# Optimization experiments

Measured on AMD Instinct MI355X. Metric: run time of the kernel, lower is better.

## Reference

```python
"""Hybrid streaming-encoder residual block (DEPTH layers), chunk-causal.

Per layer (macaron layout, pre-RMSNorm, plain residual adds):
  h = h + 0.5 * SwiGLU_1(RMSNorm(h))
  h = h + W_out [ ChunkRelAttn(group A) || MultiScalePool(group B) ]   (parallel head groups,
        both fed by ONE combined input projection of RMSNorm(h))
  h = h + CrossAttn(RMSNorm(h), RMSNorm(mem))                          (4 heads, 256 memory tokens)
  h = h + 0.5 * SwiGLU_2(RMSNorm(h))
final RMSNorm.

Inputs:  x (BATCH, SEQ, D_MODEL) float32, mem (BATCH, 256, D_MODEL) float32, plus weights.
Output:  (BATCH, SEQ, D_MODEL).
"""
import jax, jax.numpy as jnp
from jax import lax

D_MODEL = 2048
BATCH = 16
SEQ = 2048
DEPTH = 1

CHUNK = 64
LEFT_CHUNKS = 8
BAND = (LEFT_CHUNKS + 1) * CHUNK

D_MIX = D_MODEL
D_ATTN = D_MIX // 2
ATTN_HEADS = 16
ATTN_HEAD_DIM = D_ATTN // ATTN_HEADS
REL_CLIP = 128
D_POOL = D_MIX - D_ATTN
POOL_WINDOWS = (2, 4, 8, 16)
N_POOL_GROUPS = len(POOL_WINDOWS)
POOL_GROUP_DIM = D_POOL // N_POOL_GROUPS
D_IN = 3 * D_ATTN + D_POOL

N_MEM = 256
CROSS_HEADS = 4
CROSS_HEAD_DIM = 128
D_CROSS = CROSS_HEADS * CROSS_HEAD_DIM

D_FF = ((8 * D_MODEL // 3) + 255) // 256 * 256
FFN_RES_WEIGHT = 0.5
EPS = 1e-6
NEG_INF = -1e30


def rmsnorm(x, g):
    xf = x.astype(jnp.float32)
    y = xf * lax.rsqrt(jnp.mean(xf * xf, axis=-1, keepdims=True) + EPS)
    return (y * g.astype(jnp.float32)).astype(x.dtype)


def swiglu(x, w_gate, w_up, w_down):
    return (jax.nn.silu(x @ w_gate) * (x @ w_up)) @ w_down


def chunk_rel_attention(q, k, v, rel_table):
    """q,k,v: (B, S, H, Dh). Each chunk of CHUNK queries attends to its own chunk and
    the LEFT_CHUNKS previous chunks (a BAND-long key band), plus a per-head learned bias
    indexed by the clipped relative distance (query pos - key pos)."""
    B, S, H, Dh = q.shape
    nc = S // CHUNK
    pad = LEFT_CHUNKS * CHUNK
    kp = jnp.pad(k, ((0, 0), (pad, 0), (0, 0), (0, 0)))
    vp = jnp.pad(v, ((0, 0), (pad, 0), (0, 0), (0, 0)))
    q_band = pad + jnp.arange(CHUNK)
    rel = q_band[:, None] - jnp.arange(BAND)[None, :]
    rel_idx = jnp.clip(rel, -REL_CLIP, REL_CLIP) + REL_CLIP
    bias = rel_table[:, rel_idx].astype(jnp.float32)
    scale = Dh ** -0.5
    qc = q.reshape(B, nc, CHUNK, H, Dh).transpose(1, 0, 2, 3, 4)

    def one_chunk(args):
        c, qb = args
        start = c * CHUNK
        kb = lax.dynamic_slice_in_dim(kp, start, BAND, axis=1)
        vb = lax.dynamic_slice_in_dim(vp, start, BAND, axis=1)
        s = jnp.einsum('bqhd,bkhd->bhqk', qb, kb).astype(jnp.float32) * scale + bias[None]
        valid = (start + jnp.arange(BAND)) >= pad
        s = jnp.where(valid[None, None, None, :], s, NEG_INF)
        p = jax.nn.softmax(s, axis=-1).astype(vb.dtype)
        return jnp.einsum('bhqk,bkhd->bqhd', p, vb)

    out = lax.map(one_chunk, (jnp.arange(nc), qc))
    return out.transpose(1, 0, 2, 3, 4).reshape(B, S, H * Dh)


def multiscale_pool(u, w_pool, pool_scale):
    """u: (B, S, D_POOL) split into N_POOL_GROUPS channel groups; group g takes the
    trailing mean over POOL_WINDOWS[g] frames (cumulative-sum form, fewer frames at the
    start) minus the frame itself, then a per-group linear map and per-channel scale."""
    B, S, _ = u.shape
    uf = u.astype(jnp.float32)
    cs = jnp.concatenate([jnp.zeros((B, 1, D_POOL), jnp.float32), jnp.cumsum(uf, axis=1)], axis=1)
    t = jnp.arange(S)
    diffs = []
    for g, w in enumerate(POOL_WINDOWS):
        lo = jnp.maximum(t + 1 - w, 0)
        count = (t + 1 - lo).astype(jnp.float32)
        csg = cs[..., g * POOL_GROUP_DIM:(g + 1) * POOL_GROUP_DIM]
        mean = (csg[:, 1:] - csg[:, lo]) / count[None, :, None]
        diffs.append(mean - uf[..., g * POOL_GROUP_DIM:(g + 1) * POOL_GROUP_DIM])
    d = jnp.stack(diffs, axis=2).astype(u.dtype)
    y = jnp.einsum('bsgc,gcd->bsgd', d, w_pool).reshape(B, S, D_POOL)
    return y * pool_scale


def memory_cross_attention(h, mem, w_cq, w_ckv, w_co):
    B, S, _ = h.shape
    q = (h @ w_cq).reshape(B, S, CROSS_HEADS, CROSS_HEAD_DIM)
    kv = mem @ w_ckv
    k = kv[..., :D_CROSS].reshape(B, N_MEM, CROSS_HEADS, CROSS_HEAD_DIM)
    v = kv[..., D_CROSS:].reshape(B, N_MEM, CROSS_HEADS, CROSS_HEAD_DIM)
    s = jnp.einsum('bshd,bmhd->bhsm', q, k).astype(jnp.float32) * (CROSS_HEAD_DIM ** -0.5)
    p = jax.nn.softmax(s, axis=-1).astype(v.dtype)
    o = jnp.einsum('bhsm,bmhd->bshd', p, v).reshape(B, S, D_CROSS)
    return o @ w_co


def setup_inputs(seed: int = 0) -> dict:
    key = jax.random.key(seed)
    ks = jax.random.split(key, 24)
    f32 = jnp.float32

    def w(k, shape, fan_in):
        return jax.random.normal(k, shape, f32) * (fan_in ** -0.5)

    def gain(k, shape):
        return 1.0 + 0.05 * jax.random.normal(k, shape, f32)

    L = DEPTH
    return {
        "x": jax.random.normal(ks[0], (BATCH, SEQ, D_MODEL), f32),
        "mem": jax.random.normal(ks[1], (BATCH, N_MEM, D_MODEL), f32),
        "ffn1_norm": gain(ks[2], (L, D_MODEL)),
        "ffn1_w_gate": w(ks[3], (L, D_MODEL, D_FF), D_MODEL),
        "ffn1_w_up": w(ks[4], (L, D_MODEL, D_FF), D_MODEL),
        "ffn1_w_down": w(ks[5], (L, D_FF, D_MODEL), D_FF),
        "mix_norm": gain(ks[6], (L, D_MODEL)),
        "w_in": w(ks[7], (L, D_MODEL, D_IN), D_MODEL),
        "rel_bias": 0.5 * jax.random.normal(ks[8], (L, ATTN_HEADS, 2 * REL_CLIP + 1), f32),
        "w_pool": w(ks[9], (L, N_POOL_GROUPS, POOL_GROUP_DIM, POOL_GROUP_DIM), POOL_GROUP_DIM),
        "pool_scale": gain(ks[10], (L, D_POOL)),
        "w_out": w(ks[11], (L, D_MIX, D_MODEL), D_MIX),
        "cross_norm": gain(ks[12], (L, D_MODEL)),
        "mem_norm": gain(ks[13], (L, D_MODEL)),
        "w_cq": w(ks[14], (L, D_MODEL, D_CROSS), D_MODEL),
        "w_ckv": w(ks[15], (L, D_MODEL, 2 * D_CROSS), D_MODEL),
        "w_co": w(ks[16], (L, D_CROSS, D_MODEL), D_CROSS),
        "ffn2_norm": gain(ks[17], (L, D_MODEL)),
        "ffn2_w_gate": w(ks[18], (L, D_MODEL, D_FF), D_MODEL),
        "ffn2_w_up": w(ks[19], (L, D_MODEL, D_FF), D_MODEL),
        "ffn2_w_down": w(ks[20], (L, D_FF, D_MODEL), D_FF),
        "final_norm": gain(ks[21], (D_MODEL,)),
    }


def reference(x, mem, ffn1_norm, ffn1_w_gate, ffn1_w_up, ffn1_w_down, mix_norm, w_in,
              rel_bias, w_pool, pool_scale, w_out, cross_norm, mem_norm, w_cq, w_ckv, w_co,
              ffn2_norm, ffn2_w_gate, ffn2_w_up, ffn2_w_down, final_norm):
    B, S, _ = x.shape
    h = x
    for l in range(DEPTH):
        h = h + FFN_RES_WEIGHT * swiglu(rmsnorm(h, ffn1_norm[l]), ffn1_w_gate[l], ffn1_w_up[l], ffn1_w_down[l])
        z = rmsnorm(h, mix_norm[l]) @ w_in[l]
        q = z[..., 0 * D_ATTN:1 * D_ATTN].reshape(B, S, ATTN_HEADS, ATTN_HEAD_DIM)
        k = z[..., 1 * D_ATTN:2 * D_ATTN].reshape(B, S, ATTN_HEADS, ATTN_HEAD_DIM)
        v = z[..., 2 * D_ATTN:3 * D_ATTN].reshape(B, S, ATTN_HEADS, ATTN_HEAD_DIM)
        u = z[..., 3 * D_ATTN:]
        y_attn = chunk_rel_attention(q, k, v, rel_bias[l])
        y_pool = multiscale_pool(u, w_pool[l], pool_scale[l])
        h = h + jnp.concatenate([y_attn, y_pool], axis=-1) @ w_out[l]
        h = h + memory_cross_attention(rmsnorm(h, cross_norm[l]), rmsnorm(mem, mem_norm[l]),
                                       w_cq[l], w_ckv[l], w_co[l])
        h = h + FFN_RES_WEIGHT * swiglu(rmsnorm(h, ffn2_norm[l]), ffn2_w_gate[l], ffn2_w_up[l], ffn2_w_down[l])
    return rmsnorm(h, final_norm)
```

## Files before the change

### kernel.hip

```cpp
#include <hip/hip_runtime.h>
#include <hip/hip_cooperative_groups.h>
#include <cstdio>
#include <cstdint>
namespace cg = cooperative_groups;

#define LAS __attribute__((address_space(3)))
typedef unsigned short bf16_t;
typedef short bf16x8 __attribute__((ext_vector_type(8)));
typedef float f32x4 __attribute__((ext_vector_type(4)));
typedef float f32x2 __attribute__((ext_vector_type(2)));
typedef unsigned u32x4 __attribute__((ext_vector_type(4)));
typedef unsigned u32x2 __attribute__((ext_vector_type(2)));

constexpr int BATCH = 16, SEQ = 2048, DM = 2048, MTOK = BATCH * SEQ;
constexpr int DFF = 5632, DIN = 4096, DATT = 1024, DPOOL = 1024, NMEM = 256, DCROSS = 512;
constexpr int NREL = 257;
constexpr float EPS = 1e-6f;
constexpr float LOG2E = 1.4426950408889634f;

constexpr size_t MiB = 1u << 20;
constexpr size_t WS_ROWSS = 0;
constexpr size_t WS_BAR = 896 * 1024, WS_BAR_BYTES = 16384;
constexpr size_t WS_WGU1 = 1 * MiB, WS_WD1 = 45 * MiB, WS_WIN = 67 * MiB, WS_WP = 83 * MiB, WS_WOUT = 84 * MiB, WS_WCQ = 92 * MiB,
                 WS_WCKV = 94 * MiB, WS_WCO = 98 * MiB, WS_WGU2 = 100 * MiB, WS_WD2 = 144 * MiB;
constexpr size_t WS_HB = 166 * MiB;
constexpr size_t WS_ACT = 294 * MiB;
constexpr size_t WS_Z = 294 * MiB;
constexpr size_t WS_VT = 550 * MiB;
constexpr size_t WS_Y = 646 * MiB;
constexpr size_t WS_CQ = 646 * MiB, WS_CO = 678 * MiB;
constexpr size_t WS_DP = 774 * MiB;
constexpr size_t WS_MEMN = 838 * MiB;
constexpr size_t WS_KC = 854 * MiB;
constexpr size_t WS_VCT = 858 * MiB;
constexpr size_t WS_KF = 862 * MiB;
constexpr size_t WS_END = 926 * MiB;

#ifndef REP_G1NULL
#define REP_G1NULL 0
#endif
#ifndef REP_SYNC
#define REP_SYNC 0
#endif
#ifndef REP_G2
#define REP_G2 0
#endif
#ifndef REP_G2NULL
#define REP_G2NULL 0
#endif
#ifndef REP_ATTC
#define REP_ATTC 0
#endif
#ifndef REP_XATT
#define REP_XATT 1
#endif
#ifndef REP_P0
#define REP_P0 1
#endif
#ifndef REP_G1
#define REP_G1 1
#endif
#ifndef REP_ATT
#define REP_ATT 1
#endif
#ifndef REP_G3
#define REP_G3 1
#endif
constexpr int LDS_BYTES = 147456;

__device__ __forceinline__ unsigned cvt_pk_bf16(float lo, float hi) { unsigned r; asm volatile("v_cvt_pk_bf16_f32 %0, %1, %2" : "=v"(r) : "v"(lo), "v"(hi)); return r; }
__device__ __forceinline__ float bf_lo(unsigned w) { return __uint_as_float(w << 16); }
__device__ __forceinline__ float bf_hi(unsigned w) { return __uint_as_float(w & 0xffff0000u); }
__device__ __forceinline__ float wave_sum(float v) {
#pragma unroll
    for (int o = 1; o < 64; o <<= 1) v += __shfl_xor(v, o);
    return v;
}

namespace pg8 {
constexpr int BM = 256, BK = 64, HALF = 128, HTB = HALF * BK * 2, STAGE_BYTES = 8 * HTB, NXCD = 8;
__host__ __device__ __forceinline__ int lds_byte(int r, int c) { const int st = (r >> 4) * 2 + (c >> 5), rr = r & 15, cc = c & 31, ob = rr * 64 + cc * 2; return st * 1024 + (ob ^ (((ob >> 9) & 1) << 5)); }
__host__ __device__ __forceinline__ void stage_rc(int b, int& R, int& C) { const int st = b / 1024, sb = b % 1024, swz = sb ^ (((sb >> 9) & 1) << 5); R = (st >> 1) * 16 + swz / 64; C = (st & 1) * 32 + (swz % 64) / 2; }
__host__ __device__ __forceinline__ int perm32(int rho) { const int n = rho >> 4, i = rho & 15; return 8 * (i >> 2) + 4 * n + (i & 3); }

struct Unit { int pm, pn; };
struct Gemm { const bf16_t* A; const bf16_t* Bt; int lda, ldb, K, a_pn_step; size_t kblkA = 256, kblkB = 256; };

struct StaticOrder {
    int nM, nN, nwg, G, c, WGM, rev;
    __device__ void init(int M, int N, int G_, int c_, int wgm = 8, int rev_ = 0) { nM = M / BM; nN = N / BM; nwg = nM * nN; G = G_; c = c_; WGM = wgm; rev = rev_; }
    __device__ bool next(int i, Unit& u) const {
        const int nr = (nwg + G - 1) / G; if (i >= nr) return false;
        long L = (long)(rev ? nr - 1 - i : i) * G + c;
        if (L >= nwg) { if (!rev) return false; L = (long)(nr - 2 - i) * G + c; if (i + 1 >= nr) return false; }
        int wgid = (int)L; { const int q = nwg / NXCD, r = nwg % NXCD, xcd = wgid % NXCD, off = wgid / NXCD; wgid = (xcd < r ? xcd * (q + 1) : r * (q + 1) + (xcd - r) * q) + off; }
        const int nig = WGM * nN, gid = wgid / nig, fm = gid * WGM, gsz = (nM - fm) < WGM ? (nM - fm) : WGM;
        u.pm = fm + ((wgid % nig) % gsz); u.pn = (wgid % nig) / gsz; return true;
    }
};

template <int FMD> struct EpiBf {
    bf16_t* O; int ldc; int col_off; const float* rowss; const float* colscale; int t_lo, t_hi, t_rows, t_cols; bf16_t* VT; int k_lo, k_hi; bf16_t* KF;
    __device__ __forceinline__ void operator()(const f32x4 (&acc)[2][2][4][2], const Unit& u, int wr, int wc, int fr, int fq) const {
        const int row0 = u.pm * BM + wr * 64 + fr, cl = wc * 32 + 8 * fq;
        const bool tr = (u.pn >= t_lo) && (u.pn < t_hi);
        constexpr bool FM = FMD != 0;
        constexpr int FDH = FM ? FMD : 64, FKS = FDH / 32, FROWS = (FMD == 128) ? NMEM : SEQ, FNH = (FMD == 128) ? 4 : 16, FTPB = FROWS / 64;
        const bool kfm = FM && (u.pn >= k_lo) && (u.pn < k_hi);
        f32x4 cs[2][2]; float rsv[8];
#pragma unroll
        for (int bj = 0; bj < 2; ++bj)
#pragma unroll
            for (int n = 0; n < 2; ++n) cs[bj][n] = colscale ? *(const f32x4*)(colscale + u.pn * BM + bj * HALF + cl + 4 * n) : (f32x4){1.f, 1.f, 1.f, 1.f};
#pragma unroll
        for (int i = 0; i < 8; ++i) rsv[i] = rowss ? rowss[row0 + (i >> 2) * HALF + (i & 3) * 16] : 0.f;
        asm volatile("" ::: "memory");
#pragma unroll
        for (int ai = 0; ai < 2; ++ai)
#pragma unroll
            for (int m = 0; m < 4; ++m) {
                const int row = row0 + ai * HALF + m * 16;
                const float rsc = rowss ? __builtin_amdgcn_rsqf(rsv[ai * 4 + m] * (1.0f / DM) + EPS) : 1.0f;
#pragma unroll
                for (int bj = 0; bj < 2; ++bj) {
                    const f32x4 v0 = acc[ai][bj][m][0] * rsc * cs[bj][0], v1 = acc[ai][bj][m][1] * rsc * cs[bj][1];
                    u32x4 w; w.x = cvt_pk_bf16(v0[0], v0[1]); w.y = cvt_pk_bf16(v0[2], v0[3]); w.z = cvt_pk_bf16(v1[0], v1[1]); w.w = cvt_pk_bf16(v1[2], v1[3]);
                    if (FM && (kfm || tr)) {
                        const int c = (u.pn - (kfm ? k_lo : t_lo)) * BM + bj * HALF + cl, hh = c / FDH, d = c % FDH;
                        const int bb = row / FROWS, s = row % FROWS, tile = s >> 6, k = s & 63;
                        const size_t tbase = ((size_t)((bb * FNH + hh) * FTPB + tile)) * (64 * FDH);
                        if (kfm) {
                            const int kb = k >> 5, r = k & 31, mt = kb * 2 + ((r >> 2) & 1), fra = (r >> 3) * 4 + (r & 3), ks = d >> 5, fqa = (d >> 3) & 3;
                            *(u32x4*)(KF + tbase + ((mt * FKS + ks) * 64 + fqa * 16 + fra) * 8) = w;
                        } else {
                            const int dt = d >> 4, fra0 = d & 15, kb = k >> 5, fqa = (k & 31) >> 3, e8 = k & 7;
                            bf16_t* p = VT + tbase + ((dt * 2 + kb) * 64 + fqa * 16 + fra0) * 8 + e8;
                            p[0] = (bf16_t)(w.x & 0xffffu); p[8] = (bf16_t)(w.x >> 16); p[16] = (bf16_t)(w.y & 0xffffu); p[24] = (bf16_t)(w.y >> 16);
                            p[32] = (bf16_t)(w.z & 0xffffu); p[40] = (bf16_t)(w.z >> 16); p[48] = (bf16_t)(w.w & 0xffffu); p[56] = (bf16_t)(w.w >> 16);
                        }
                    } else if (!tr) { *(u32x4*)(O + (size_t)row * ldc + col_off + u.pn * BM + bj * HALF + cl) = w; }
                    else {
                        const int cv = (u.pn - t_lo) * BM + bj * HALF + cl, b = row / t_rows, s = row - b * t_rows;
                        bf16_t* p = VT + ((size_t)b * t_cols + cv) * t_rows + s;
                        p[0] = (bf16_t)(w.x & 0xffffu); p[(size_t)t_rows] = (bf16_t)(w.x >> 16); p[(size_t)2 * t_rows] = (bf16_t)(w.y & 0xffffu); p[(size_t)3 * t_rows] = (bf16_t)(w.y >> 16);
                        p[(size_t)4 * t_rows] = (bf16_t)(w.z & 0xffffu); p[(size_t)5 * t_rows] = (bf16_t)(w.z >> 16); p[(size_t)6 * t_rows] = (bf16_t)(w.w & 0xffffu); p[(size_t)7 * t_rows] = (bf16_t)(w.w >> 16);
                    }
                }
            }
    }
};
__device__ __forceinline__ float silu_mul(float g, float u) { return g * __builtin_amdgcn_rcpf(1.0f + __expf(-g)) * u; }
struct EpiSwiglu {
    bf16_t* O; int ldc; const float* rowss;
    __device__ __forceinline__ void operator()(const f32x4 (&acc)[2][2][4][2], const Unit& u, int wr, int wc, int fr, int fq) const {
        const int row0 = u.pm * BM + wr * 64 + fr, cl = wc * 32 + 8 * fq;
        float rsv[8];
#pragma unroll
        for (int i = 0; i < 8; ++i) rsv[i] = rowss[row0 + (i >> 2) * HALF + (i & 3) * 16];
        asm volatile("" ::: "memory");
#pragma unroll
        for (int ai = 0; ai < 2; ++ai)
#pragma unroll
            for (int m = 0; m < 4; ++m) {
                const int row = row0 + ai * HALF + m * 16;
                const float rsc = __builtin_amdgcn_rsqf(rsv[ai * 4 + m] * (1.0f / DM) + EPS);
                const f32x4 g0 = acc[ai][0][m][0] * rsc, g1 = acc[ai][0][m][1] * rsc, u0 = acc[ai][1][m][0] * rsc, u1 = acc[ai][1][m][1] * rsc;
                u32x4 w;
                w.x = cvt_pk_bf16(silu_mul(g0[0], u0[0]), silu_mul(g0[1], u0[1])); w.y = cvt_pk_bf16(silu_mul(g0[2], u0[2]), silu_mul(g0[3], u0[3]));
                w.z = cvt_pk_bf16(silu_mul(g1[0], u1[0]), silu_mul(g1[1], u1[1])); w.w = cvt_pk_bf16(silu_mul(g1[2], u1[2]), silu_mul(g1[3], u1[3]));
                *(u32x4*)(O + ((size_t)u.pn * MTOK + row) * HALF + cl) = w;
            }
    }
};
template <bool F32IN> struct EpiRes {
    const float* hin_f; bf16_t* hb; float* rowss_out; float alpha;
    static constexpr int DEPTH = F32IN ? 2 : 4, NV = F32IN ? 4 : 2;
    __device__ __forceinline__ void ld(f32x4 (&hv)[4], size_t off) const {
        if (F32IN) { hv[0] = *(const f32x4*)(hin_f + off); hv[1] = *(const f32x4*)(hin_f + off + 4); hv[2] = *(const f32x4*)(hin_f + off + HALF); hv[3] = *(const f32x4*)(hin_f + off + HALF + 4); }
        else { hv[0] = __builtin_bit_cast(f32x4, *(const u32x4*)(hb + off)); hv[1] = __builtin_bit_cast(f32x4, *(const u32x4*)(hb + off + HALF)); }
    }
    __device__ __forceinline__ void operator()(const f32x4 (&acc)[2][2][4][2], const Unit& u, int wr, int wc, int fr, int fq) const {
        const int row0 = u.pm * BM + wr * 64 + fr, cl = u.pn * BM + wc * 32 + 8 * fq;
        f32x4 hv[DEPTH][4];
#pragma unroll
        for (int gi = 0; gi < DEPTH; ++gi) ld(hv[gi], (size_t)(row0 + (gi >> 2) * HALF + (gi & 3) * 16) * DM + cl);
#pragma unroll
        for (int gi = 0; gi < 8; ++gi) {
            const int ai = gi >> 2, m = gi & 3, cb = gi % DEPTH;
            asm volatile("" ::: "memory");
            const int row = row0 + ai * HALF + m * 16; const size_t off = (size_t)row * DM + cl;
            float ss = 0.f;
            u32x4 wv[2];
#pragma unroll
            for (int bj = 0; bj < 2; ++bj) {
                f32x4 o0, o1;
                if (F32IN) { o0 = hv[cb][2 * bj]; o1 = hv[cb][2 * bj + 1]; }
                else { const u32x4 q = __builtin_bit_cast(u32x4, hv[cb][bj]); o0 = (f32x4){bf_lo(q.x), bf_hi(q.x), bf_lo(q.y), bf_hi(q.y)}; o1 = (f32x4){bf_lo(q.z), bf_hi(q.z), bf_lo(q.w), bf_hi(q.w)}; }
                const f32x4 h0 = o0 + acc[ai][bj][m][0] * alpha, h1 = o1 + acc[ai][bj][m][1] * alpha;
                ss += (h0[0] * h0[0] + h0[1] * h0[1]) + (h0[2] * h0[2] + h0[3] * h0[3]) + (h1[0] * h1[0] + h1[1] * h1[1]) + (h1[2] * h1[2] + h1[3] * h1[3]);
                wv[bj].x = cvt_pk_bf16(h0[0], h0[1]); wv[bj].y = cvt_pk_bf16(h0[2], h0[3]); wv[bj].z = cvt_pk_bf16(h1[0], h1[1]); wv[bj].w = cvt_pk_bf16(h1[2], h1[3]);
            }
            if (gi + DEPTH < 8) ld(hv[cb], (size_t)(row0 + ((gi + DEPTH) >> 2) * HALF + ((gi + DEPTH) & 3) * 16) * DM + cl);
            *(u32x4*)(hb + off) = wv[0]; *(u32x4*)(hb + off + HALF) = wv[1];
            ss += __shfl_xor(ss, 16); ss += __shfl_xor(ss, 32);
            if (rowss_out && fq == 0) __hip_atomic_fetch_add(rowss_out + row, ss, __ATOMIC_RELAXED, __HIP_MEMORY_SCOPE_AGENT);
        }
    }
};

struct EpiNull {
    __device__ __forceinline__ void operator()(const f32x4 (&acc)[2][2][4][2], const Unit& u, int wr, int wc, int fr, int fq) const {
#pragma unroll
        for (int ai = 0; ai < 2; ++ai)
#pragma unroll
            for (int bj = 0; bj < 2; ++bj)
#pragma unroll
                for (int m = 0; m < 4; ++m) asm volatile("" :: "v"(acc[ai][bj][m][0]), "v"(acc[ai][bj][m][1]));
    }
};

template <class Epi, bool ALIGN_EPI = true, int AUX_A = 0>
__device__ __forceinline__ void gemm_phase(LAS unsigned char* lds, const Gemm g, const StaticOrder& S, const Epi& E) {
    int tid_l = threadIdx.x; asm volatile("" : "+v"(tid_l));
    const int tid = tid_l, wid = __builtin_amdgcn_readfirstlane(tid >> 6), lane = tid & 63, wr = wid >> 2, wc = wid & 3, fr = lane & 15, fq = lane >> 4;
    const int K = g.K, nt = K / BK;
    unsigned voffA[2], voffB[2];
#pragma unroll
    for (int i = 0; i < 2; ++i) { int R, C; stage_rc(tid * 16 + i * 8192, R, C); const int Rb = (R & ~31) + perm32(R & 31);
        voffA[i] = (unsigned)(R * g.lda + C) * 2u; voffB[i] = (unsigned)(Rb * g.ldb + C) * 2u; }
    const size_t kstep = (size_t)(BK * 2);
    const size_t hstepA = (size_t)HALF * g.lda * 2, hstepB = (size_t)HALF * g.ldb * 2;
    const size_t tstepA = 2 * hstepA, tstepB = 2 * hstepB;
    const unsigned ldsw = (unsigned)wid * 1024u;
    const int aoff = lds_byte(wr * 64 + fr, fq * 8), boff = lds_byte(wc * 32 + fr, fq * 8);
#define PG8_SA(b, h) (((b) * 2 + (h)) * HTB)
#define PG8_SB(b, h) ((4 + (b) * 2 + (h)) * HTB)
#define PG8_STAGE_X(bufoff, gbase, voff, aux) do { _Pragma("unroll") for (int _i = 0; _i < 2; ++_i) \
        __builtin_amdgcn_global_load_lds((const unsigned*)((const char*)(gbase) + (voff)[_i]), (LAS unsigned*)(lds + (bufoff) + ldsw + _i * 8192), 16, 0, aux); } while (0)
#define PG8_STAGE(bufoff, gbase, voff) PG8_STAGE_X(bufoff, gbase, voff, 0)
#define PG8_LDA(dst, b, h) do { _Pragma("unroll") for (int m = 0; m < 4; ++m) _Pragma("unroll") for (int k = 0; k < 2; ++k) dst[m][k] = *(const LAS bf16x8*)(lds + PG8_SA(b, h) + aoff + m * 2048 + k * 1024); } while (0)
#define PG8_LDB(dst, b, h) do { _Pragma("unroll") for (int n = 0; n < 2; ++n) _Pragma("unroll") for (int k = 0; k < 2; ++k) dst[n][k] = *(const LAS bf16x8*)(lds + PG8_SB(b, h) + boff + n * 2048 + k * 1024); } while (0)
#define PG8_MMA(ai, bj, At, Bt) do { __builtin_amdgcn_s_setprio(1); _Pragma("unroll") for (int m = 0; m < 4; ++m) _Pragma("unroll") for (int n = 0; n < 2; ++n) _Pragma("unroll") for (int k = 0; k < 2; ++k) \
        acc[ai][bj][m][n] = __builtin_amdgcn_mfma_f32_16x16x32_bf16(Bt[n][k], At[m][k], acc[ai][bj][m][n], 0, 0, 0); __builtin_amdgcn_s_setprio(0); } while (0)
#define PG8_WAIT_V(n) asm volatile("s_waitcnt vmcnt(" #n ")" ::: "memory")
#define PG8_WAIT_L(n) asm volatile("s_waitcnt lgkmcnt(" #n ")" ::: "memory")
#define PG8_BAR __builtin_amdgcn_s_barrier()
#define PG8_SCHED __builtin_amdgcn_sched_barrier(0)
    Unit cur, nxt; int ui = 0;
    if (!S.next(0, cur)) return;
    f32x4 acc[2][2][4][2];
#pragma unroll
    for (int a = 0; a < 2; ++a)
#pragma unroll
        for (int b = 0; b < 2; ++b)
#pragma unroll
            for (int m = 0; m < 4; ++m)
#pragma unroll
                for (int n = 0; n < 2; ++n) acc[a][b][m][n] = (f32x4){0.f, 0.f, 0.f, 0.f};
    bf16x8 At[4][2], B0[2][2], B1[2][2];
    const char* cA = (const char*)g.A + (size_t)cur.pm * tstepA + (size_t)cur.pn * g.a_pn_step; const char* cB = (const char*)g.Bt + (size_t)cur.pn * tstepB;
    PG8_STAGE(PG8_SB(0, 0), cB, voffB); PG8_STAGE(PG8_SB(0, 1), cB + hstepB, voffB); PG8_STAGE_X(PG8_SA(0, 0), cA, voffA, AUX_A); PG8_STAGE_X(PG8_SA(0, 1), cA + hstepA, voffA, AUX_A);
    if (wr == 1) PG8_BAR;
    PG8_WAIT_V(2); PG8_BAR;
    PG8_STAGE(PG8_SB(1, 0), cB + kstep, voffB); PG8_STAGE_X(PG8_SA(1, 0), cA + kstep, voffA, AUX_A); PG8_STAGE(PG8_SB(1, 1), cB + hstepB + kstep, voffB);
    PG8_WAIT_V(6); PG8_BAR;
    for (;;) {
        const bool has_next = S.next(ui + 1, nxt);
        const char* nA = has_next ? (const char*)g.A + (size_t)nxt.pm * tstepA + (size_t)nxt.pn * g.a_pn_step : cA; const char* nB = has_next ? (const char*)g.Bt + (size_t)nxt.pn * tstepB : cB;
        for (int t = 0; t < nt; t += 2) {
            const bool last = (t == nt - 2);
            const size_t kbi = (size_t)(t >> 1);
            const char* a1 = cA + kbi * g.kblkA + kstep;
            const char* a2 = last ? nA : cA + (kbi + 1) * g.kblkA; const char* b2 = last ? nB : cB + (kbi + 1) * g.kblkB;
            const char* a3 = a2 + kstep; const char* b3 = b2 + kstep;
            PG8_LDB(B0, 0, 0); PG8_LDB(B1, 0, 1); PG8_SCHED; PG8_LDA(At, 0, 0); PG8_STAGE_X(PG8_SA(1, 1), a1 + hstepA, voffA, AUX_A);
            PG8_WAIT_V(8); PG8_WAIT_L(0); PG8_BAR; PG8_MMA(0, 0, At, B0); PG8_MMA(0, 1, At, B1); PG8_BAR; PG8_SCHED;
            PG8_LDA(At, 0, 1); PG8_STAGE(PG8_SB(0, 0), b2, voffB); PG8_STAGE(PG8_SB(0, 1), b2 + hstepB, voffB); PG8_STAGE_X(PG8_SA(0, 0), a2, voffA, AUX_A);
            PG8_WAIT_V(8); PG8_WAIT_L(0); PG8_BAR; PG8_MMA(1, 0, At, B0); PG8_MMA(1, 1, At, B1); PG8_BAR; PG8_SCHED;
            PG8_LDB(B0, 1, 0); PG8_LDB(B1, 1, 1); PG8_SCHED; PG8_LDA(At, 1, 0); PG8_STAGE_X(PG8_SA(0, 1), a2 + hstepA, voffA, AUX_A);
            PG8_WAIT_V(8); PG8_WAIT_L(0); PG8_BAR; PG8_MMA(0, 0, At, B0); PG8_MMA(0, 1, At, B1); PG8_BAR; PG8_SCHED;
            PG8_LDA(At, 1, 1); PG8_STAGE(PG8_SB(1, 0), b3, voffB); PG8_STAGE(PG8_SB(1, 1), b3 + hstepB, voffB); PG8_STAGE_X(PG8_SA(1, 0), a3, voffA, AUX_A);
            PG8_WAIT_V(8); PG8_WAIT_L(0); PG8_BAR; PG8_MMA(1, 0, At, B0); PG8_MMA(1, 1, At, B1); PG8_BAR; PG8_SCHED;
        }
        if constexpr (ALIGN_EPI) { if (wr == 0) PG8_BAR; }
        E(acc, cur, wr, wc, fr, fq);
        if (!has_next) break;
#pragma unroll
        for (int a = 0; a < 2; ++a)
#pragma unroll
            for (int b = 0; b < 2; ++b)
#pragma unroll
                for (int m = 0; m < 4; ++m)
#pragma unroll
                    for (int n = 0; n < 2; ++n) acc[a][b][m][n] = (f32x4){0.f, 0.f, 0.f, 0.f};
        cur = nxt; cA = nA; cB = nB; ++ui;
        if constexpr (ALIGN_EPI) { if (wr == 1) PG8_BAR; }
    }
    PG8_WAIT_V(0);
    if constexpr (!ALIGN_EPI) { if (wr == 0) PG8_BAR; }
    PG8_BAR;
#undef PG8_SA
#undef PG8_SB
#undef PG8_STAGE
#undef PG8_STAGE_X
#undef PG8_LDA
#undef PG8_LDB
#undef PG8_MMA
#undef PG8_WAIT_V
#undef PG8_WAIT_L
#undef PG8_BAR
#undef PG8_SCHED
}
}

template <int DH, bool BIAS, int NT, bool PF, bool COAL = false, bool VDB = true>
__device__ __forceinline__ void attn_wave32(const bf16_t* __restrict__ Qp, int ldq, const bf16_t* __restrict__ Kp, int ldk, const bf16_t* __restrict__ Vp, int ldv,
                                            bf16_t* __restrict__ Op, int ldo, int ntiles, float sc, const LAS float* tab, int rel_base, int lane) {
    constexpr int KS = DH / 32, DT = DH / 16;
    asm volatile("" : "+v"(lane));
    const int fr = lane & 15, fq = lane >> 4;
    bf16x8 qf[NT][KS];
#pragma unroll
    for (int nt = 0; nt < NT; ++nt)
#pragma unroll
        for (int ks = 0; ks < KS; ++ks) qf[nt][ks] = *(const bf16x8*)(Qp + (size_t)(nt * 16 + fr) * ldq + ks * 32 + fq * 8);
    f32x4 o[DT][NT];
#pragma unroll
    for (int dt = 0; dt < DT; ++dt)
#pragma unroll
        for (int nt = 0; nt < NT; ++nt) o[dt][nt] = (f32x4){0.f, 0.f, 0.f, 0.f};
    float mrun[NT], lrun[NT];
#pragma unroll
    for (int nt = 0; nt < NT; ++nt) { mrun[nt] = -1e30f; lrun[nt] = 0.f; }
    const bf16_t* kbase = Kp + (size_t)(8 * (fr >> 2) + (fr & 3)) * ldk + fq * 8;
    const bf16_t* vbase = Vp + (size_t)fr * ldv + fq * 8;
    bf16x8 kf[4][KS], vfA[DT][2], vfB[DT][2];
#define ATT_LOADK(tt) do { _Pragma("unroll") for (int mt = 0; mt < 4; ++mt) _Pragma("unroll") for (int ks = 0; ks < KS; ++ks) \
        kf[mt][ks] = COAL ? *(const bf16x8*)(Kp + (size_t)(tt) * (64 * DH) + (mt * KS + ks) * 512 + lane * 8) \
                          : *(const bf16x8*)(kbase + (size_t)((tt) * 64 + (mt >> 1) * 32 + 4 * (mt & 1)) * ldk + ks * 32); } while (0)
#define ATT_LOADV(dst, tt) do { _Pragma("unroll") for (int dt = 0; dt < DT; ++dt) _Pragma("unroll") for (int kb = 0; kb < 2; ++kb) \
        dst[dt][kb] = COAL ? *(const bf16x8*)(Vp + (size_t)(tt) * (64 * DH) + (dt * 2 + kb) * 512 + lane * 8) \
                           : *(const bf16x8*)(vbase + (size_t)(dt * 16) * ldv + (tt) * 64 + kb * 32); } while (0)
#define ATT_BODY(t, vcur, vnext) do { \
        const int tn_ = ((t) + 1 < ntiles) ? (t) + 1 : (t); \
        if (PF && VDB) ATT_LOADV(vnext, tn_); else if (PF) ATT_LOADV(vcur, t); else ATT_LOADK(t); \
        f32x4 s[4][NT]; \
        _Pragma("unroll") for (int mt = 0; mt < 4; ++mt) _Pragma("unroll") for (int nt = 0; nt < NT; ++nt) { s[mt][nt] = (f32x4){0.f, 0.f, 0.f, 0.f}; \
            _Pragma("unroll") for (int ks = 0; ks < KS; ++ks) s[mt][nt] = __builtin_amdgcn_mfma_f32_16x16x32_bf16(kf[mt][ks], qf[nt][ks], s[mt][nt], 0, 0, 0); } \
        if (PF) ATT_LOADK(tn_); \
        bf16x8 pf[NT][2]; \
          \
        const LAS float* tb_ = tab + (rel_base - 64 * (t) + fr - 8 * fq + 63 - 39); \
        _Pragma("unroll") for (int nt = 0; nt < NT; ++nt) { \
            float mloc = -1e30f; \
            _Pragma("unroll") for (int mt = 0; mt < 4; ++mt) _Pragma("unroll") for (int j = 0; j < 4; ++j) { \
                float v = s[mt][nt][j] * sc; \
                if (BIAS) v += tb_[39 + nt * 16 - ((mt >> 1) * 32 + 4 * (mt & 1) + j)]; \
                s[mt][nt][j] = v; mloc = fmaxf(mloc, v); } \
            mloc = fmaxf(mloc, __shfl_xor(mloc, 16)); mloc = fmaxf(mloc, __shfl_xor(mloc, 32)); \
            const float mnew = fmaxf(mrun[nt], mloc), alpha = __builtin_amdgcn_exp2f(mrun[nt] - mnew); \
            mrun[nt] = mnew; \
            float ls = 0.f; \
// ... 165 lines not shown
    cg::grid_group grid = cg::this_grid();
    LAS unsigned char* lds = (LAS unsigned char*)lds_raw;
    const int tid = threadIdx.x, lane = tid & 63, wave = __builtin_amdgcn_readfirstlane(tid >> 6);
    const int G = gridDim.x, bx = blockIdx.x;
    const int gw = bx * 8 + wave, NGW = G * 8;
    volatile LAS unsigned* bst = (volatile LAS unsigned*)(lds + 131072 + 64);
    if (tid < 2) bst[tid] = 0u;
    __syncthreads();
    const XcdBarrier xbar = xcd_barrier_post((unsigned*)(P.ws + WS_BAR), bst);
#ifndef WGM_RES
#define WGM_RES 8
#endif
#ifndef REV_DOWN
#define REV_DOWN 1
#endif
#define RUN_GEMM_ON(EPI, gM, gN, gdesc, edesc, G_, c_) do { pg8::StaticOrder S_; S_.init((gM), (gN), (G_), (c_), ((gN) == DM) ? WGM_RES : 8); pg8::gemm_phase<EPI>(lds, (gdesc), S_, (edesc)); } while (0)
#define RUN_GEMM(EPI, gM, gN, gdesc, edesc) RUN_GEMM_ON(EPI, gM, gN, gdesc, edesc, G, bx)
#ifndef AUX_DOWN
#define AUX_DOWN 0
#endif
#define RUN_GEMM_NT(EPI, gM, gN, gdesc, edesc) do { pg8::StaticOrder S_; S_.init((gM), (gN), G, bx, ((gN) == DM) ? WGM_RES : 8, REV_DOWN); pg8::gemm_phase<EPI, true, AUX_DOWN>(lds, (gdesc), S_, (edesc)); } while (0)

    for (int rep_ = 0; rep_ < REP_P0; ++rep_) {
        LAS float* scr = (LAS float*)(lds + wave * 16384);
        for (int it = gw; it < N_EARLY; it += NGW) CONVERT_ITEM(it, lane);
        for (int i = bx * 512 + tid; i < 4 * MTOK; i += G * 512) rowss[MTOK + i] = 0.f;
        for (int m = gw; m < MTOK; m += NGW) {
            const f32x4* xr = (const f32x4*)(P.x + (size_t)m * DM) + lane; u32x2* o8 = (u32x2*)(HB + (size_t)m * DM) + lane; float s = 0.f;
#pragma unroll
            for (int j = 0; j < 8; ++j) { const f32x4 v = xr[64 * j]; s += (v[0] * v[0] + v[1] * v[1]) + (v[2] * v[2] + v[3] * v[3]); u32x2 w; w.x = cvt_pk_bf16(v[0], v[1]); w.y = cvt_pk_bf16(v[2], v[3]); o8[64 * j] = w; }
            s = wave_sum(s); if (lane == 0) rowss[m] = s;
        }
        for (int m = gw; m < BATCH * NMEM; m += NGW) {
            const f32x4* xr = (const f32x4*)(P.mem + (size_t)m * DM) + lane; const f32x4* gr = (const f32x4*)P.mem_norm + lane; u32x2* o8 = (u32x2*)(MEMN + (size_t)m * DM) + lane;
            f32x4 v[8]; float s = 0.f;
#pragma unroll
            for (int j = 0; j < 8; ++j) { v[j] = xr[64 * j]; s += (v[j][0] * v[j][0] + v[j][1] * v[j][1]) + (v[j][2] * v[j][2] + v[j][3] * v[j][3]); }
            const float rs = __builtin_amdgcn_rsqf(wave_sum(s) * (1.0f / DM) + EPS);
#pragma unroll
            for (int j = 0; j < 8; ++j) { const f32x4 gg = gr[64 * j]; const f32x4 y = v[j] * rs * gg; u32x2 w; w.x = cvt_pk_bf16(y[0], y[1]); w.y = cvt_pk_bf16(y[2], y[3]); o8[64 * j] = w; }
        }
    }
    grid.sync();
    for (int rep_ = 0; rep_ < REP_G1; ++rep_)
    RUN_GEMM(pg8::EpiSwiglu, MTOK, 2 * DFF, (pg8::Gemm{HB, Wgu1, DM, DM, DM, 0}), (pg8::EpiSwiglu{ACT, DFF, rowss}));
    for (int rep_ = 0; rep_ < REP_G1NULL; ++rep_)
    RUN_GEMM(pg8::EpiNull, MTOK, 2 * DFF, (pg8::Gemm{HB, Wgu1, DM, DM, DM, 0}), (pg8::EpiNull{}));
    for (int rep_ = 0; rep_ < REP_SYNC; ++rep_) grid.sync();
    xcd_barrier(xbar);
    for (int rep_ = 0; rep_ < REP_G2NULL; ++rep_)
    RUN_GEMM(pg8::EpiNull, MTOK, DM, (pg8::Gemm{ACT, Wd1, 128, 128, DFF, 0, (size_t)0, (size_t)DM * 256}), (pg8::EpiNull{}));
    for (int rep_ = 0; rep_ < REP_G2; ++rep_)
    RUN_GEMM(pg8::EpiRes<true>, MTOK, DM, (pg8::Gemm{ACT, Wd1, 128, 128, DFF, 0, (size_t)MTOK * 256, (size_t)DM * 256}), (pg8::EpiRes<true>{P.x, HB, nullptr, 0.5f}));
    RUN_GEMM_NT(pg8::EpiRes<true>, MTOK, DM, (pg8::Gemm{ACT, Wd1, 128, 128, DFF, 0, (size_t)MTOK * 256, (size_t)DM * 256}), (pg8::EpiRes<true>{P.x, HB, rowss + 1 * MTOK, 0.5f}));
    xcd_barrier(xbar);
    for (int rep_ = 0; rep_ < REP_G3; ++rep_)
    RUN_GEMM(pg8::EpiBf<64>, MTOK, DIN, (pg8::Gemm{HB, Win, DM, DM, DM, 0}), (pg8::EpiBf<64>{Z, DIN, 0, rowss + 1 * MTOK, nullptr, 8, 12, SEQ, DATT, VT, 4, 8, KF}));
    xcd_barrier(xbar);
    for (int rep_ = 0; rep_ < REP_ATT; ++rep_) {
        for (int task = gw; task < (MTOK / 64) * 4; task += NGW) {
            const int gi = task & 3, rt = task >> 2, sub = lane >> 5, cgi = lane & 31, w = 2 << gi;
            const int t0 = rt * 64 + sub * 32, tpos = t0 & (SEQ - 1);
            const bf16_t* up = Z + (size_t)t0 * DIN + 3 * DATT + gi * 256 + cgi * 8;
            bf16_t* dp = DP + (size_t)t0 * DPOOL + gi * 256 + cgi * 8;
            float sum[8];
#pragma unroll
            for (int e = 0; e < 8; ++e) sum[e] = 0.f;
            for (int i = 1; i < w; ++i) if (tpos - i >= 0) { const u32x4 v = *(const u32x4*)(up - (size_t)i * DIN);
                sum[0] += bf_lo(v.x); sum[1] += bf_hi(v.x); sum[2] += bf_lo(v.y); sum[3] += bf_hi(v.y); sum[4] += bf_lo(v.z); sum[5] += bf_hi(v.z); sum[6] += bf_lo(v.w); sum[7] += bf_hi(v.w); }
#pragma nounroll
            for (int r0 = 0; r0 < 32; r0 += 8) {
                u32x4 cv[8], ov[8];
#pragma unroll
                for (int j = 0; j < 8; ++j) cv[j] = *(const u32x4*)(up + (size_t)(r0 + j) * DIN);
#pragma unroll
                for (int j = 0; j < 8; ++j) { const int rr = r0 + j - w + 1; ov[j] = (tpos + rr >= 0) ? *(const u32x4*)(up + (ptrdiff_t)rr * DIN) : (u32x4){0u, 0u, 0u, 0u}; }
#pragma unroll
                for (int j = 0; j < 8; ++j) {
                    const u32x4 v = cv[j], q = ov[j];
                    const float cur[8] = {bf_lo(v.x), bf_hi(v.x), bf_lo(v.y), bf_hi(v.y), bf_lo(v.z), bf_hi(v.z), bf_lo(v.w), bf_hi(v.w)};
                    const float old[8] = {bf_lo(q.x), bf_hi(q.x), bf_lo(q.y), bf_hi(q.y), bf_lo(q.z), bf_hi(q.z), bf_lo(q.w), bf_hi(q.w)};
                    const int have = tpos + r0 + j + 1; const float inv = 1.0f / (float)(have < w ? have : w);
                    float d[8];
#pragma unroll
                    for (int e = 0; e < 8; ++e) { sum[e] += cur[e]; d[e] = sum[e] * inv - cur[e]; sum[e] -= old[e]; }
                    u32x4 o; o.x = cvt_pk_bf16(d[0], d[1]); o.y = cvt_pk_bf16(d[2], d[3]); o.z = cvt_pk_bf16(d[4], d[5]); o.w = cvt_pk_bf16(d[6], d[7]);
                    *(u32x4*)(dp + (size_t)(r0 + j) * DPOOL) = o;
                }
            }
        }
        LAS float* tab = (LAS float*)lds;
        for (int bh = bx; bh < BATCH * 16; bh += G) {
            const int b = bh >> 4, h = bh & 15;
            __syncthreads();
            for (int i = tid; i < 704; i += 512) { int rel = i - 63; rel = rel < -128 ? -128 : (rel > 128 ? 128 : rel); tab[i] = P.rel_bias[h * NREL + rel + 128] * LOG2E; }
            __syncthreads();
            const bool first = (bh == bx);
#pragma nounroll
            for (int stage = 0; stage < 2; ++stage) {
                const bool do_att = first ? ((((wave >> 2) & 1) == stage)) : (stage == 0);
                if (do_att) {
#pragma nounroll
                    for (int i = 0; i < 8; ++i) {
                        const int c = i * 4 + (wave >> 1), half = wave & 1, j0 = c < 8 ? 8 - c : 0, kstart = (c - 8 + j0) * 64;
                        const size_t qrow = (size_t)b * SEQ + c * 64 + half * 32;
                        attn_wave32<64, true, 2, true, true>(Z + qrow * DIN + h * 64, DIN, KF + ((size_t)(b * 16 + h) * SEQ + kstart) * 64, 0,
                                              VT + ((size_t)(b * 16 + h) * SEQ + kstart) * 64, 0, Y + qrow * DM + h * 64, DM, 9 - j0, 0.125f * LOG2E, tab, half * 32 + (8 - j0) * 64, lane);
                    }
                } else if (first) {
                    int ln = threadIdx.x & 63; asm volatile("" : "+v"(ln));
                    LAS float* scr2 = (LAS float*)(lds + 4096 + wave * 8448);
#define scr scr2
#pragma nounroll
                    for (int it = N_EARLY + gw; it < NITEMS; it += NGW) CONVERT_ITEM(it, ln);
#undef scr
                }
            }
        }
        __syncthreads();
    }
    xcd_barrier(xbar);
    if (G >= 128 && bx < 64) {
        RUN_GEMM_ON(pg8::EpiBf<128>, BATCH * NMEM, 2 * DCROSS, (pg8::Gemm{MEMN, Wckv, DM, DM, DM, 0}), (pg8::EpiBf<128>{KC, DCROSS, 0, nullptr, nullptr, 2, 4, NMEM, DCROSS, VCT, 0, 2, KC}), 64, bx);
    } else if (G >= 128) {
        RUN_GEMM_ON(pg8::EpiBf<0>, MTOK, DPOOL, (pg8::Gemm{DP, Wp, DPOOL, 256, 256, 512}), (pg8::EpiBf<0>{Y, DM, DATT, nullptr, P.pool_scale, 0, 0, 1, 1, nullptr, 0, 0, nullptr}), G - 64, bx - 64);
    } else {
        RUN_GEMM(pg8::EpiBf<128>, BATCH * NMEM, 2 * DCROSS, (pg8::Gemm{MEMN, Wckv, DM, DM, DM, 0}), (pg8::EpiBf<128>{KC, DCROSS, 0, nullptr, nullptr, 2, 4, NMEM, DCROSS, VCT, 0, 2, KC}));
        RUN_GEMM(pg8::EpiBf<0>, MTOK, DPOOL, (pg8::Gemm{DP, Wp, DPOOL, 256, 256, 512}), (pg8::EpiBf<0>{Y, DM, DATT, nullptr, P.pool_scale, 0, 0, 1, 1, nullptr, 0, 0, nullptr}));
    }
    xcd_barrier(xbar);
    RUN_GEMM(pg8::EpiRes<false>, MTOK, DM, (pg8::Gemm{Y, Wout, DM, DM, DM, 0}), (pg8::EpiRes<false>{nullptr, HB, rowss + 2 * MTOK, 1.0f}));
    xcd_barrier(xbar);
    RUN_GEMM(pg8::EpiBf<0>, MTOK, DCROSS, (pg8::Gemm{HB, Wcq, DM, DM, DM, 0}), (pg8::EpiBf<0>{CQ, DCROSS, 0, rowss + 2 * MTOK, nullptr, 0, 0, 1, 1, nullptr, 0, 0, nullptr}));
    xcd_barrier(xbar);
    for (int rep_ = 0; rep_ < REP_XATT; ++rep_) {
        for (int it = bx; it < BATCH * 16; it += G) {
            const int b = it >> 4, sub = it & 15;
#pragma nounroll
            for (int r = 0; r < 4; ++r) {
                const int wu = r * 8 + wave, head = wu & 3, qblk = wu >> 2;
                const size_t qrow = (size_t)b * SEQ + sub * 128 + qblk * 16;
#ifndef NO_ATT9
                attn_wave32<128, false, 1, true, true, false>(CQ + qrow * DCROSS + head * 128, DCROSS, KC + (size_t)(b * 4 + head) * NMEM * 128, 0,
                                        VCT + (size_t)(b * 4 + head) * NMEM * 128, 0, CO + qrow * DCROSS + head * 128, DCROSS, 4, 0.08838834764831845f * LOG2E, nullptr, 0, lane);
#endif
            }
        }
    }
    xcd_barrier(xbar);
    RUN_GEMM(pg8::EpiRes<false>, MTOK, DM, (pg8::Gemm{CO, Wco, DCROSS, DCROSS, DCROSS, 0}), (pg8::EpiRes<false>{nullptr, HB, rowss + 3 * MTOK, 1.0f}));
    xcd_barrier(xbar);
    RUN_GEMM(pg8::EpiSwiglu, MTOK, 2 * DFF, (pg8::Gemm{HB, Wgu2, DM, DM, DM, 0}), (pg8::EpiSwiglu{ACT, DFF, rowss + 3 * MTOK}));
    xcd_barrier(xbar);
    RUN_GEMM_NT(pg8::EpiRes<false>, MTOK, DM, (pg8::Gemm{ACT, Wd2, 128, 128, DFF, 0, (size_t)MTOK * 256, (size_t)DM * 256}), (pg8::EpiRes<false>{nullptr, HB, rowss + 4 * MTOK, 0.5f}));
    xcd_barrier(xbar);
    {
        const float* rs4 = rowss + 4 * MTOK;
        for (int m = gw; m < MTOK; m += NGW) {
            const u32x2* hr = (const u32x2*)(HB + (size_t)m * DM) + lane; f32x4* xr = (f32x4*)(P.out + (size_t)m * DM) + lane; const f32x4* gr = (const f32x4*)P.final_norm + lane;
            const float rs = __builtin_amdgcn_rsqf(rs4[m] * (1.0f / DM) + EPS);
#pragma unroll
            for (int j = 0; j < 8; ++j) { const u32x2 q = hr[64 * j]; const f32x4 v = (f32x4){bf_lo(q.x), bf_hi(q.x), bf_lo(q.y), bf_hi(q.y)}; xr[64 * j] = v * rs * gr[64 * j]; }
        }
    }
#undef RUN_GEMM
#undef RUN_GEMM_ON
#undef RUN_GEMM_NT
}

extern "C" void kernel_launch(void* const* d_in, const int* in_sizes, int n_in, void* d_out, int out_size, void* d_ws, size_t ws_size, hipStream_t stream) {
    static int grid_blocks = 0;
    if (grid_blocks == 0) {
        if (n_in != 22 || in_sizes[0] != MTOK * DM || out_size != MTOK * DM || ws_size < WS_END) {
            fprintf(stderr, "kernel_launch: unexpected shapes (n_in %d, in0 %d, out %d, ws %zu)\n", n_in, n_in > 0 ? in_sizes[0] : -1, out_size, ws_size); grid_blocks = -1; return; }
        int dev = 0, cus = 0, per_cu = 0;
        hipGetDevice(&dev);
        hipDeviceGetAttribute(&cus, hipDeviceAttributeMultiprocessorCount, dev);
        if (hipFuncSetAttribute((const void*)fwd_megakernel, hipFuncAttributeMaxDynamicSharedMemorySize, LDS_BYTES) != hipSuccess) { fprintf(stderr, "kernel_launch: hipFuncSetAttribute failed\n"); grid_blocks = -1; return; }
        if (hipOccupancyMaxActiveBlocksPerMultiprocessor(&per_cu, (const void*)fwd_megakernel, 512, LDS_BYTES) != hipSuccess || per_cu < 1) { fprintf(stderr, "kernel_launch: occupancy query gave %d\n", per_cu); per_cu = 1; }
        (void)hipGetLastError();
        grid_blocks = cus * per_cu;
    }
    if (grid_blocks < 0) return;
    Params p{};
    const float* const* in = (const float* const*)d_in;
    p.x = in[0]; p.mem = in[1]; p.ffn1_norm = in[2]; p.ffn1_wg = in[3]; p.ffn1_wu = in[4]; p.ffn1_wd = in[5]; p.mix_norm = in[6]; p.w_in = in[7]; p.rel_bias = in[8];
    p.w_pool = in[9]; p.pool_scale = in[10]; p.w_out = in[11]; p.cross_norm = in[12]; p.mem_norm = in[13]; p.w_cq = in[14]; p.w_ckv = in[15]; p.w_co = in[16];
    p.ffn2_norm = in[17]; p.ffn2_wg = in[18]; p.ffn2_wu = in[19]; p.ffn2_wd = in[20]; p.final_norm = in[21];
    p.out = (float*)d_out; p.ws = (unsigned char*)d_ws;
    if (hipMemsetAsync((char*)d_ws + WS_BAR, 0, WS_BAR_BYTES, stream) != hipSuccess) { fprintf(stderr, "kernel_launch: memset of the barrier words failed\n"); return; }
    void* args[] = {&p};
    hipError_t e = hipLaunchCooperativeKernel((const void*)fwd_megakernel, dim3(grid_blocks), dim3(512), args, LDS_BYTES, stream);
    if (e != hipSuccess) fprintf(stderr, "cooperative launch failed: %s (grid %d)\n", hipGetErrorString(e), grid_blocks);
}
```

Before: 5.390 ms.

## Fuse final RMSNorm into last down-projection epilogue with per-row-block counters

When the grid has 256 blocks, the last FFN down-projection epilogue keeps the residual sum in registers. It accumulates the row sum of squares atomically, then waits on a per-row-block counter until all 8 column tiles have contributed. It then writes the final normalized fp32 output directly. This drops a grid-wide barrier and a separate pass that re-reads HB. In exchange, blocks spin-wait on each other inside the GEMM, which relies on all tiles of a row block being co-resident and adds counter memory in the barrier workspace.

```diff
diff --git a/kernel.hip b/kernel.hip
--- a/kernel.hip
+++ b/kernel.hip
@@ -20,7 +20,7 @@
 
 constexpr size_t MiB = 1u << 20;
 constexpr size_t WS_ROWSS = 0;
-constexpr size_t WS_BAR = 896 * 1024, WS_BAR_BYTES = 16384;
+constexpr size_t WS_BAR = 896 * 1024, WS_BAR_BYTES = 49152, WS_PCNT = WS_BAR + 16384;
 constexpr size_t WS_WGU1 = 1 * MiB, WS_WD1 = 45 * MiB, WS_WIN = 67 * MiB, WS_WP = 83 * MiB, WS_WOUT = 84 * MiB, WS_WCQ = 92 * MiB,
                  WS_WCKV = 94 * MiB, WS_WCO = 98 * MiB, WS_WGU2 = 100 * MiB, WS_WD2 = 144 * MiB;
 constexpr size_t WS_HB = 166 * MiB;
@@ -208,6 +208,56 @@
     }
 };
 
+struct EpiResFinal {
+    bf16_t* hb; float* rowss_out; float alpha; float* out; const float* gain; unsigned* cnt;
+    __device__ __forceinline__ void operator()(f32x4 (&acc)[2][2][4][2], const Unit& u, int wr, int wc, int fr, int fq) const {
+        const int row0 = u.pm * BM + wr * 64 + fr, cl = u.pn * BM + wc * 32 + 8 * fq;
+        u32x4 hv[4][2];
+#pragma unroll
+        for (int gi = 0; gi < 4; ++gi) { const size_t off = (size_t)(row0 + (gi >> 2) * HALF + (gi & 3) * 16) * DM + cl; hv[gi][0] = *(const u32x4*)(hb + off); hv[gi][1] = *(const u32x4*)(hb + off + HALF); }
+#pragma unroll
+        for (int gi = 0; gi < 8; ++gi) {
+            const int ai = gi >> 2, m = gi & 3, cb = gi & 3;
+            asm volatile("" ::: "memory");
+            const int row = row0 + ai * HALF + m * 16;
+            float ss = 0.f;
+#pragma unroll
+            for (int bj = 0; bj < 2; ++bj) {
+                const u32x4 q = hv[cb][bj];
+                const f32x4 h0 = (f32x4){bf_lo(q.x), bf_hi(q.x), bf_lo(q.y), bf_hi(q.y)} + acc[ai][bj][m][0] * alpha, h1 = (f32x4){bf_lo(q.z), bf_hi(q.z), bf_lo(q.w), bf_hi(q.w)} + acc[ai][bj][m][1] * alpha;
+                ss += (h0[0] * h0[0] + h0[1] * h0[1]) + (h0[2] * h0[2] + h0[3] * h0[3]) + (h1[0] * h1[0] + h1[1] * h1[1]) + (h1[2] * h1[2] + h1[3] * h1[3]);
+                acc[ai][bj][m][0] = h0; acc[ai][bj][m][1] = h1;
+            }
+            if (gi + 4 < 8) { const size_t offn = (size_t)(row0 + ((gi + 4) >> 2) * HALF + ((gi + 4) & 3) * 16) * DM + cl; hv[cb][0] = *(const u32x4*)(hb + offn); hv[cb][1] = *(const u32x4*)(hb + offn + HALF); }
+            ss += __shfl_xor(ss, 16); ss += __shfl_xor(ss, 32);
+            if (fq == 0) __hip_atomic_fetch_add(rowss_out + row, ss, __ATOMIC_RELAXED, __HIP_MEMORY_SCOPE_AGENT);
+        }
+        asm volatile("s_waitcnt vmcnt(0)" ::: "memory");
+        __builtin_amdgcn_s_barrier(); asm volatile("" ::: "memory");
+        if (threadIdx.x == 0) {
+            unsigned* c = cnt + 64 * u.pm;
+            __hip_atomic_fetch_add(c, 1u, __ATOMIC_RELAXED, __HIP_MEMORY_SCOPE_AGENT);
+            unsigned sp = 0;
+            while (__hip_atomic_load(c, __ATOMIC_RELAXED, __HIP_MEMORY_SCOPE_AGENT) < 8u) { __builtin_amdgcn_s_sleep(1); if (++sp > (1u << 22)) break; }
+            __builtin_amdgcn_fence(__ATOMIC_ACQUIRE, "agent");
+            asm volatile("s_waitcnt vmcnt(0)" ::: "memory");
+        }
+        __builtin_amdgcn_s_barrier(); asm volatile("" ::: "memory");
+        float rsv[8];
+#pragma unroll
+        for (int i = 0; i < 8; ++i) rsv[i] = __hip_atomic_load(rowss_out + row0 + (i >> 2) * HALF + (i & 3) * 16, __ATOMIC_RELAXED, __HIP_MEMORY_SCOPE_AGENT);
+        f32x4 gv[2][2];
+#pragma unroll
+        for (int bj = 0; bj < 2; ++bj) { gv[bj][0] = *(const f32x4*)(gain + cl + bj * HALF); gv[bj][1] = *(const f32x4*)(gain + cl + bj * HALF + 4); }
+#pragma unroll
+        for (int gi = 0; gi < 8; ++gi) {
+            const int ai = gi >> 2, m = gi & 3; const size_t off = (size_t)(row0 + ai * HALF + m * 16) * DM + cl;
+            const float rs = __builtin_amdgcn_rsqf(rsv[gi] * (1.0f / DM) + EPS);
+#pragma unroll
+            for (int bj = 0; bj < 2; ++bj) { *(f32x4*)(out + off + bj * HALF) = acc[ai][bj][m][0] * rs * gv[bj][0]; *(f32x4*)(out + off + bj * HALF + 4) = acc[ai][bj][m][1] * rs * gv[bj][1]; }
+        }
+    }
+};
 struct EpiNull {
     __device__ __forceinline__ void operator()(const f32x4 (&acc)[2][2][4][2], const Unit& u, int wr, int wc, int fr, int fq) const {
 #pragma unroll
@@ -679,15 +729,21 @@
     xcd_barrier(xbar);
     RUN_GEMM(pg8::EpiSwiglu, MTOK, 2 * DFF, (pg8::Gemm{HB, Wgu2, DM, DM, DM, 0}), (pg8::EpiSwiglu{ACT, DFF, rowss + 3 * MTOK}));
     xcd_barrier(xbar);
-    RUN_GEMM_NT(pg8::EpiRes<false>, MTOK, DM, (pg8::Gemm{ACT, Wd2, 128, 128, DFF, 0, (size_t)MTOK * 256, (size_t)DM * 256}), (pg8::EpiRes<false>{nullptr, HB, rowss + 4 * MTOK, 0.5f}));
-    xcd_barrier(xbar);
-    {
-        const float* rs4 = rowss + 4 * MTOK;
-        for (int m = gw; m < MTOK; m += NGW) {
-            const u32x2* hr = (const u32x2*)(HB + (size_t)m * DM) + lane; f32x4* xr = (f32x4*)(P.out + (size_t)m * DM) + lane; const f32x4* gr = (const f32x4*)P.final_norm + lane;
-            const float rs = __builtin_amdgcn_rsqf(rs4[m] * (1.0f / DM) + EPS);
-#pragma unroll
-            for (int j = 0; j < 8; ++j) { const u32x2 q = hr[64 * j]; const f32x4 v = (f32x4){bf_lo(q.x), bf_hi(q.x), bf_lo(q.y), bf_hi(q.y)}; xr[64 * j] = v * rs * gr[64 * j]; }
+    if (G == 256) {
+        pg8::StaticOrder S_; S_.init(MTOK, DM, G, bx, 4, 0);
+        pg8::gemm_phase<pg8::EpiResFinal, true, AUX_DOWN>(lds, (pg8::Gemm{ACT, Wd2, 128, 128, DFF, 0, (size_t)MTOK * 256, (size_t)DM * 256}), S_,
+                                                          (pg8::EpiResFinal{HB, rowss + 4 * MTOK, 0.5f, P.out, P.final_norm, (unsigned*)(P.ws + WS_PCNT)}));
+    } else {
+        RUN_GEMM_NT(pg8::EpiRes<false>, MTOK, DM, (pg8::Gemm{ACT, Wd2, 128, 128, DFF, 0, (size_t)MTOK * 256, (size_t)DM * 256}), (pg8::EpiRes<false>{nullptr, HB, rowss + 4 * MTOK, 0.5f}));
+        xcd_barrier(xbar);
+        {
+            const float* rs4 = rowss + 4 * MTOK;
+            for (int m = gw; m < MTOK; m += NGW) {
+                const u32x2* hr = (const u32x2*)(HB + (size_t)m * DM) + lane; f32x4* xr = (f32x4*)(P.out + (size_t)m * DM) + lane; const f32x4* gr = (const f32x4*)P.final_norm + lane;
+                const float rs = __builtin_amdgcn_rsqf(rs4[m] * (1.0f / DM) + EPS);
+    #pragma unroll
+                for (int j = 0; j < 8; ++j) { const u32x2 q = hr[64 * j]; const f32x4 v = (f32x4){bf_lo(q.x), bf_hi(q.x), bf_lo(q.y), bf_hi(q.y)}; xr[64 * j] = v * rs * gr[64 * j]; }
+            }
         }
     }
 #undef RUN_GEMM
```

After: 5.331 ms. No clear change (-1.1%).
